# Optimization experiments

Measured on AMD Instinct MI355X. Metric: run time of the kernel, lower is better.

## Reference

```python
import numpy as np
import jax, jax.numpy as jnp
from jax import lax

D_MODEL = 1024
BATCH = 2
SEQ = 8192
DEPTH = 2

HEAD_DIM = 64
ROPE_THETA = 10000.0
RMS_EPS = 1e-6
Q_BLOCK = 128
NEG_INF = -1e30
FORCE = 1e30

POOL_WINDOWS = (2, 4, 8, 16)
POOL_GROUPS = len(POOL_WINDOWS)
POOL_GROUP_DIM = D_MODEL // 16
POOL_DIM = POOL_GROUPS * POOL_GROUP_DIM
POOL_MAXW = max(POOL_WINDOWS)

NSA_HEADS = D_MODEL // 128
NSA_KV_GROUPS = 2
NSA_HPG = NSA_HEADS // NSA_KV_GROUPS
NSA_DIM = NSA_HEADS * HEAD_DIM
NSA_KV_DIM = NSA_KV_GROUPS * HEAD_DIM
CMP_BLOCK = 32
CMP_STRIDE = 16
CMP_HIDDEN = 256
SEL_BLOCK = 64
SEL_COUNT = 16
WINDOW = 512

MOBA_HEADS = 4
MOBA_DIM = MOBA_HEADS * HEAD_DIM
MOBA_BLOCK = 256
MOBA_TOPK = 3

D_FF = ((8 * D_MODEL + 3 * 256 - 1) // (3 * 256)) * 256

IN_SIZES = (POOL_DIM, NSA_DIM, 6 * NSA_KV_DIM, 3 * NSA_HEADS, 3 * MOBA_DIM, 3 * D_MODEL)
IN_COLS = sum(IN_SIZES)


def rms_norm(x, g):
    xf = x.astype(jnp.float32)
    y = xf * lax.rsqrt(jnp.mean(xf * xf, axis=-1, keepdims=True) + RMS_EPS)
    return (y * g.astype(jnp.float32)).astype(x.dtype)


def rope_tables(seq):
    pos = jnp.arange(seq, dtype=jnp.float32)
    inv_freq = ROPE_THETA ** (-jnp.arange(0, HEAD_DIM, 2, dtype=jnp.float32) / HEAD_DIM)
    ang = pos[:, None] * inv_freq[None, :]
    return jnp.cos(ang), jnp.sin(ang)


def apply_rope(x, cos, sin):
    half = HEAD_DIM // 2
    x1, x2 = x[..., :half], x[..., half:]
    c = cos[:, None, :].astype(x.dtype)
    s = sin[:, None, :].astype(x.dtype)
    return jnp.concatenate([x1 * c - x2 * s, x2 * c + x1 * s], axis=-1)


def masked_softmax(scores, mask):
    s = jnp.where(mask, scores.astype(jnp.float32), NEG_INF)
    m = jnp.max(s, axis=-1, keepdims=True)
    p = jnp.exp(s - m) * mask
    return p / jnp.maximum(jnp.sum(p, axis=-1, keepdims=True), 1e-30)


def pool_mixer(u, pool_w, pool_scale):
    B, S, C = u.shape
    uf = u.astype(jnp.float32)
    csum = jnp.concatenate([jnp.zeros((B, POOL_MAXW, C), jnp.float32), jnp.cumsum(uf, axis=1)], axis=1)
    t = jnp.arange(S)
    pooled = []
    for gi, w in enumerate(POOL_WINDOWS):
        sl = slice(gi * POOL_GROUP_DIM, (gi + 1) * POOL_GROUP_DIM)
        total = csum[:, POOL_MAXW:POOL_MAXW + S, sl] - csum[:, POOL_MAXW - w:POOL_MAXW - w + S, sl]
        count = jnp.minimum(t + 1, w).astype(jnp.float32)
        pooled.append(total / count[None, :, None])
    d = jnp.concatenate(pooled, axis=-1) - uf
    d = d.reshape(B, S, POOL_GROUPS, POOL_GROUP_DIM)
    y = jnp.einsum("bsgc,gce->bsge", d, pool_w.astype(jnp.float32)).reshape(B, S, C)
    return (y * pool_scale.astype(jnp.float32)).astype(u.dtype)


def nsa_compress(kv, pos_emb, w1, b1, w2, b2):
    B, S, G, D = kv.shape
    n_cmp = (S - CMP_BLOCK) // CMP_STRIDE + 1
    idx = jnp.arange(n_cmp)[:, None] * CMP_STRIDE + jnp.arange(CMP_BLOCK)[None, :]
    blocks = kv[:, idx] + pos_emb[:, None, :]
    flat = blocks.transpose(0, 1, 3, 2, 4).reshape(B, n_cmp, G, CMP_BLOCK * D)
    hid = jax.nn.gelu(flat @ w1 + b1)
    return hid @ w2 + b2


def nsa_mixer(q, k_cmp, v_cmp, k_sel, v_sel, k_win, v_win, gate_logits, cmp_pos, cmp_w1, cmp_b1, cmp_w2, cmp_b2):
    B, S = q.shape[0], q.shape[1]
    G, Hg, D = NSA_KV_GROUPS, NSA_HPG, HEAD_DIM
    scale = HEAD_DIM ** -0.5
    qg = q.reshape(B, S, G, Hg, D)
    kc = nsa_compress(k_cmp, cmp_pos[0], cmp_w1[0], cmp_b1[0], cmp_w2[0], cmp_b2[0])
    vc = nsa_compress(v_cmp, cmp_pos[1], cmp_w1[1], cmp_b1[1], cmp_w2[1], cmp_b2[1])
    n_cmp = kc.shape[1]
    n_sel = S // SEL_BLOCK
    n_top = min(SEL_COUNT, n_sel)
    ratio = SEL_BLOCK // CMP_STRIDE
    overlap = CMP_BLOCK // CMP_STRIDE
    agg_w = np.convolve(np.ones(ratio), np.ones(overlap))
    pad_front = overlap - 1
    pad_back = ratio * n_sel + len(agg_w) - 1 - pad_front - n_cmp
    cmp_end = jnp.arange(n_cmp) * CMP_STRIDE + CMP_BLOCK - 1
    k_sel_blk = k_sel.transpose(0, 2, 1, 3).reshape(B, G, n_sel, SEL_BLOCK, D)
    v_sel_blk = v_sel.transpose(0, 2, 1, 3).reshape(B, G, n_sel, SEL_BLOCK, D)
    k_win_pad = jnp.pad(k_win, ((0, 0), (WINDOW, 0), (0, 0), (0, 0)))
    v_win_pad = jnp.pad(v_win, ((0, 0), (WINDOW, 0), (0, 0), (0, 0)))
    b_idx = jnp.arange(B)[:, None, None, None]
    g_idx = jnp.arange(G)[None, :, None, None]
    blk = jnp.arange(n_sel)

    def chunk(c):
        q0 = c * Q_BLOCK
        tq = q0 + jnp.arange(Q_BLOCK)
        qc = lax.dynamic_slice_in_dim(qg, q0, Q_BLOCK, axis=1)
        s_cmp = jnp.einsum("bqghd,bngd->bghqn", qc, kc) * scale
        p_cmp = masked_softmax(s_cmp, cmp_end[None, :] <= tq[:, None])
        o_cmp = jnp.einsum("bghqn,bngd->bqghd", p_cmp.astype(vc.dtype), vc)
        p_grp = jnp.sum(p_cmp, axis=2)
        p_pad = jnp.pad(p_grp, ((0, 0), (0, 0), (0, 0), (pad_front, pad_back)))
        p_slc = sum(float(agg_w[w]) * p_pad[..., w:w + ratio * n_sel:ratio] for w in range(len(agg_w)))
        cur = tq // SEL_BLOCK
        started = blk[None, :] <= cur[:, None]
        forced = (blk[None, :] == 0) | (blk[None, :] == cur[:, None]) | (blk[None, :] == cur[:, None] - 1)
        s_slc = jnp.where(forced, FORCE, jnp.where(started, p_slc, NEG_INF))
        _, sel = lax.top_k(s_slc, n_top)
        kb = k_sel_blk[b_idx, g_idx, sel].reshape(B, G, Q_BLOCK, n_top * SEL_BLOCK, D)
        vb = v_sel_blk[b_idx, g_idx, sel].reshape(B, G, Q_BLOCK, n_top * SEL_BLOCK, D)
        kpos = (sel[..., None] * SEL_BLOCK + jnp.arange(SEL_BLOCK)).reshape(B, G, Q_BLOCK, n_top * SEL_BLOCK)
        m_sel = (kpos <= tq[:, None])[:, :, None]
        s_sel = jnp.einsum("bqghd,bgqnd->bghqn", qc, kb) * scale
        p_sel = masked_softmax(s_sel, m_sel)
        o_sel = jnp.einsum("bghqn,bgqnd->bqghd", p_sel.astype(vb.dtype), vb)
        kw = lax.dynamic_slice_in_dim(k_win_pad, q0, Q_BLOCK + WINDOW, axis=1)
        vw = lax.dynamic_slice_in_dim(v_win_pad, q0, Q_BLOCK + WINDOW, axis=1)
        kpos_w = q0 - WINDOW + jnp.arange(Q_BLOCK + WINDOW)
        m_win = (kpos_w[None, :] <= tq[:, None]) & (kpos_w[None, :] > tq[:, None] - WINDOW) & (kpos_w[None, :] >= 0)
        s_win = jnp.einsum("bqghd,bkgd->bghqk", qc, kw) * scale
        p_win = masked_softmax(s_win, m_win)
        o_win = jnp.einsum("bghqk,bkgd->bqghd", p_win.astype(vw.dtype), vw)
        return o_cmp, o_sel, o_win

    o_cmp, o_sel, o_win = lax.map(chunk, jnp.arange(S // Q_BLOCK))

    def unchunk(y):
        return jnp.moveaxis(y, 0, 1).reshape(B, S, NSA_HEADS, D)

    g = jax.nn.sigmoid(gate_logits)
    out = g[..., 0:1] * unchunk(o_cmp) + g[..., 1:2] * unchunk(o_sel) + g[..., 2:3] * unchunk(o_win)
    return out.reshape(B, S, NSA_DIM)


def moba_mixer(q, k, v):
    B, S, H, D = q.shape
    scale = HEAD_DIM ** -0.5
    n_blk = -(-S // MOBA_BLOCK)
    s_pad = n_blk * MOBA_BLOCK - S
    k_pad = jnp.pad(k, ((0, 0), (0, s_pad), (0, 0), (0, 0)))
    v_pad = jnp.pad(v, ((0, 0), (0, s_pad), (0, 0), (0, 0)))
    k_blk = k_pad.reshape(B, n_blk, MOBA_BLOCK, H, D).transpose(0, 3, 1, 2, 4)
    v_blk = v_pad.reshape(B, n_blk, MOBA_BLOCK, H, D).transpose(0, 3, 1, 2, 4)
    k_mean = jnp.mean(k_blk.astype(jnp.float32), axis=3).astype(k.dtype)
    n_top = max(1, min(MOBA_TOPK, n_blk - 1))
    b_idx = jnp.arange(B)[:, None, None, None]
    h_idx = jnp.arange(H)[None, :, None, None]
    blk = jnp.arange(n_blk)

    def chunk(c):
        q0 = c * Q_BLOCK
        tq = q0 + jnp.arange(Q_BLOCK)
        own = q0 // MOBA_BLOCK
        qc = lax.dynamic_slice_in_dim(q, q0, Q_BLOCK, axis=1)
        s_gate = jnp.einsum("bqhd,bhnd->bhqn", qc, k_mean).astype(jnp.float32)
        s_gate = jnp.where(blk < own, s_gate, NEG_INF)
        _, sel = lax.top_k(s_gate, n_top)
        sel_ok = sel < own
        kb = k_blk[b_idx, h_idx, sel].reshape(B, H, Q_BLOCK, n_top * MOBA_BLOCK, D)
        vb = v_blk[b_idx, h_idx, sel].reshape(B, H, Q_BLOCK, n_top * MOBA_BLOCK, D)
        s_sel = jnp.einsum("bqhd,bhqnd->bhqn", qc, kb) * scale
        m_sel = jnp.repeat(sel_ok, MOBA_BLOCK, axis=-1)
        ko = lax.dynamic_slice_in_dim(k_pad, own * MOBA_BLOCK, MOBA_BLOCK, axis=1)
        vo = lax.dynamic_slice_in_dim(v_pad, own * MOBA_BLOCK, MOBA_BLOCK, axis=1)
        s_own = jnp.einsum("bqhd,bkhd->bhqk", qc, ko) * scale
        kpos = own * MOBA_BLOCK + jnp.arange(MOBA_BLOCK)
        m_own = jnp.broadcast_to(kpos[None, :] <= tq[:, None], (B, H, Q_BLOCK, MOBA_BLOCK))
        p = masked_softmax(jnp.concatenate([s_sel, s_own], axis=-1),
                           jnp.concatenate([m_sel, m_own], axis=-1)).astype(v.dtype)
        n_s = n_top * MOBA_BLOCK
        return (jnp.einsum("bhqn,bhqnd->bqhd", p[..., :n_s], vb)
                + jnp.einsum("bhqk,bkhd->bqhd", p[..., n_s:], vo))

    out = lax.map(chunk, jnp.arange(S // Q_BLOCK))
    return jnp.moveaxis(out, 0, 1).reshape(B, S, H * D)


def setup_inputs(seed: int = 0) -> dict:
    key = jax.random.key(seed)
    ks = jax.random.split(key, 20)
    f32 = jnp.float32

    def nrm(k, shape, s):
        return jax.random.normal(k, shape, f32) * s

    return {
        "x": nrm(ks[0], (BATCH, SEQ, D_MODEL), 1.0),
        "attn_norm": 1.0 + nrm(ks[1], (DEPTH, D_MODEL), 0.05),
        "w_in": nrm(ks[2], (DEPTH, D_MODEL, IN_COLS), D_MODEL ** -0.5),
        "b_in": nrm(ks[3], (DEPTH, IN_COLS), 0.02),
        "pool_w": nrm(ks[4], (DEPTH, POOL_GROUPS, POOL_GROUP_DIM, POOL_GROUP_DIM), POOL_GROUP_DIM ** -0.5),
        "pool_scale": 1.0 + nrm(ks[5], (DEPTH, POOL_DIM), 0.05),
        "cmp_pos": nrm(ks[6], (DEPTH, 2, CMP_BLOCK, HEAD_DIM), 0.1),
        "cmp_w1": nrm(ks[7], (DEPTH, 2, CMP_BLOCK * HEAD_DIM, CMP_HIDDEN), (CMP_BLOCK * HEAD_DIM) ** -0.5),
        "cmp_b1": nrm(ks[8], (DEPTH, 2, CMP_HIDDEN), 0.02),
        "cmp_w2": nrm(ks[9], (DEPTH, 2, CMP_HIDDEN, HEAD_DIM), CMP_HIDDEN ** -0.5),
        "cmp_b2": nrm(ks[10], (DEPTH, 2, HEAD_DIM), 0.02),
        "w_br_pool": nrm(ks[11], (DEPTH, POOL_DIM, D_MODEL), POOL_DIM ** -0.5),
        "w_br_nsa": nrm(ks[12], (DEPTH, NSA_DIM, D_MODEL), NSA_DIM ** -0.5),
        "w_br_moba": nrm(ks[13], (DEPTH, MOBA_DIM, D_MODEL), MOBA_DIM ** -0.5),
        "w_out": nrm(ks[14], (DEPTH, D_MODEL, D_MODEL), D_MODEL ** -0.5),
# ... rest of the reference not shown
```

## Files before the change

kernel.hip:

```cpp
#include <hip/hip_runtime.h>
#include <hip/hip_cooperative_groups.h>
#include <cstdio>
#include <cstdint>
#include <cmath>
namespace cg = cooperative_groups;

#define LAS __attribute__((address_space(3)))
typedef unsigned short bf16_t;
typedef short bf16x8 __attribute__((ext_vector_type(8)));
typedef short s16x4 __attribute__((ext_vector_type(4)));
typedef float f32x2 __attribute__((ext_vector_type(2)));
typedef float f32x4 __attribute__((ext_vector_type(4)));
typedef float f32x16 __attribute__((ext_vector_type(16)));
typedef unsigned u32x4 __attribute__((ext_vector_type(4)));
typedef unsigned u32x2 __attribute__((ext_vector_type(2)));
typedef __bf16 bf16x2_t __attribute__((ext_vector_type(2)));

constexpr int SEQ = 8192, BATCH = 2, MTOK = BATCH * SEQ, DM = 1024, DEPTH = 2;
constexpr int IN_COLS = 5400, NIN = 5632, DFF = 2816, NGU = 5632;
constexpr float RMS_EPS = 1e-6f;
constexpr float QSCALE = 0.125f * 1.4426950408889634f;

__device__ __forceinline__ unsigned cvtpk(float lo, float hi) { f32x2 v = {lo, hi}; bf16x2_t b = __builtin_convertvector(v, bf16x2_t); return __builtin_bit_cast(unsigned, b); }
__device__ __forceinline__ float bflo(unsigned w) { return __uint_as_float(w << 16); }
// ... 213 lines not shown
    static constexpr bool KHOOK = false;
    const float* base; float* out; bf16_t* xb; float* ssp;
    __device__ __forceinline__ void operator()(const f32x4 (&acc)[2][2][4][2], const Unit& u, int wr, int wc, int fr, int fq) const {
        asm volatile("" : "+v"(fr), "+v"(fq));
#pragma unroll
        for (int ai = 0; ai < 2; ++ai)
#pragma unroll
            for (int m = 0; m < 4; ++m) {
                const int row = u.pm * 256 + ai * 128 + wr * 64 + m * 16 + fr;
                float ss = 0.f;
#pragma unroll
                for (int bj = 0; bj < 2; ++bj) {
                    const size_t off = (size_t)row * DM + u.pn * 256 + bj * 128 + wc * 32 + 8 * fq;
                    const f32x4 v0 = acc[ai][bj][m][0] + *(const f32x4*)(base + off), v1 = acc[ai][bj][m][1] + *(const f32x4*)(base + off + 4);
                    *(f32x4*)(out + off) = v0; *(f32x4*)(out + off + 4) = v1;
                    *(u32x4*)(xb + off) = pack8(v0, v1);
                    ss += (v0[0] * v0[0] + v0[1] * v0[1]) + (v0[2] * v0[2] + v0[3] * v0[3]) + (v1[0] * v1[0] + v1[1] * v1[1]) + (v1[2] * v1[2] + v1[3] * v1[3]);
                }
                ss += __shfl_xor(ss, 16); ss += __shfl_xor(ss, 32);
                if (fq == 0) ssp[(size_t)row * 16 + u.pn * 4 + wc] = ss;
                asm volatile("" ::: "memory");
            }
    }
};
struct EpiSwiGLU {
    static constexpr bool KHOOK = false;
    const float* ssp; bf16_t* H;
    __device__ __forceinline__ void operator()(const f32x4 (&acc)[2][2][4][2], const Unit& u, int wr, int wc, int fr, int fq) const {
        asm volatile("" : "+v"(fr), "+v"(fq));
#pragma unroll
        for (int ai = 0; ai < 2; ++ai)
#pragma unroll
            for (int m = 0; m < 4; ++m) {
                const int row = u.pm * 256 + ai * 128 + wr * 64 + m * 16 + fr;
                const float rstd = row_rstd(ssp, row);
                f32x4 o[2];
#pragma unroll
                for (int n = 0; n < 2; ++n)
#pragma unroll
                    for (int e = 0; e < 4; ++e) { const float gt = acc[ai][0][m][n][e] * rstd, up = acc[ai][1][m][n][e] * rstd; o[n][e] = gt * sigmoidf_(gt) * up; }
                *(u32x4*)(H + (size_t)row * DFF + u.pn * 128 + wc * 32 + 8 * fq) = pack8(o[0], o[1]);
                asm volatile("" ::: "memory");
            }
    }
};
#ifndef ABL_NSA_SCALE
#define ABL_NSA_SCALE
#endif
#ifndef ABL_MOBA_SCALE
#define ABL_MOBA_SCALE
#endif
namespace att {
constexpr int KCS = 1040, KSLOT = 8 * KCS, VSLOT = 8192;
constexpr int L_K0 = 0, L_K1 = KSLOT, L_V0 = 2 * KSLOT, L_V1 = 2 * KSLOT + VSLOT, L_WSF = 2 * KSLOT + 2 * VSLOT, L_PS = L_WSF + 8 * 256, L_MSK = L_PS + 64 * 128 * 4,
              L_UNI = L_MSK + 1024, L_LIST = L_UNI + 64, L_END = L_LIST + 512, L_OT = L_END + 64, L_TOTAL = L_OT + 8 * 8192;
#define LBAR() asm volatile("s_waitcnt lgkmcnt(0)\n\ts_barrier" ::: "memory")
#define LWAIT() asm volatile("s_waitcnt lgkmcnt(0)" ::: "memory")
__device__ __forceinline__ int crow(int r, int hi) { return (r & 3) + 8 * (r >> 2) + 4 * hi; }
__device__ __forceinline__ float swap_other(float v, int hi) { auto rr = __builtin_amdgcn_permlane32_swap(__float_as_uint(v), __float_as_uint(v), false, false); return __uint_as_float(hi ? rr[0] : rr[1]); }
__device__ __forceinline__ void qkt(f32x16& p0, f32x16& p1, const LAS char* Ks, const bf16x8* qr, const f32x16& cinit, int r32, int hi) {
    const LAS char* kb = Ks + hi * KCS + r32 * 16;
#pragma unroll
    for (int d0 = 0; d0 < 4; ++d0) {
        const bf16x8 b0 = *(const LAS bf16x8*)(kb + d0 * 2 * KCS), b1 = *(const LAS bf16x8*)(kb + d0 * 2 * KCS + 512);
        if (d0 == 0) { p0 = __builtin_amdgcn_mfma_f32_32x32x16_bf16(b0, qr[0], cinit, 0, 0, 0); p1 = __builtin_amdgcn_mfma_f32_32x32x16_bf16(b1, qr[0], cinit, 0, 0, 0); }
        else { p0 = __builtin_amdgcn_mfma_f32_32x32x16_bf16(b0, qr[d0], p0, 0, 0, 0); p1 = __builtin_amdgcn_mfma_f32_32x32x16_bf16(b1, qr[d0], p1, 0, 0, 0); } }
}
struct VFrag { s16x4 lo[8], hi[8]; };
typedef short v4i16_t __attribute__((ext_vector_type(4)));
__device__ __forceinline__ s16x4 vtr(const LAS char* p) { return __builtin_bit_cast(s16x4, __builtin_amdgcn_ds_read_tr16_b64_v4i16((LAS v4i16_t*)p)); }
__device__ __forceinline__ void v_issue(VFrag& F, const LAS char* vp) {
#pragma unroll
    for (int d0 = 0; d0 < 2; ++d0)
#pragma unroll
        for (int ks = 0; ks < 4; ++ks) { F.lo[d0 * 4 + ks] = vtr(vp + d0 * 4096 + ks * 1024); F.hi[d0 * 4 + ks] = vtr(vp + d0 * 4096 + ks * 1024 + 512); }
}
template <bool SUM> __device__ __forceinline__ void pv(f32x16* o, f32x16& osum, VFrag& F, bf16x8 pa0, bf16x8 pa1, bf16x8 pa2, bf16x8 pa3) {
#define PK(k) (bf16x8){F.lo[k][0], F.lo[k][1], F.lo[k][2], F.lo[k][3], F.hi[k][0], F.hi[k][1], F.hi[k][2], F.hi[k][3]}
    const bf16x8 ones = {0x3F80, 0x3F80, 0x3F80, 0x3F80, 0x3F80, 0x3F80, 0x3F80, 0x3F80};
    __builtin_amdgcn_s_setprio(1);
    o[0] = __builtin_amdgcn_mfma_f32_32x32x16_bf16(pa0, PK(0), o[0], 0, 0, 0);
    o[1] = __builtin_amdgcn_mfma_f32_32x32x16_bf16(pa0, PK(4), o[1], 0, 0, 0);
    if (SUM) osum = __builtin_amdgcn_mfma_f32_32x32x16_bf16(pa0, ones, osum, 0, 0, 0);
    o[0] = __builtin_amdgcn_mfma_f32_32x32x16_bf16(pa1, PK(1), o[0], 0, 0, 0);
    o[1] = __builtin_amdgcn_mfma_f32_32x32x16_bf16(pa1, PK(5), o[1], 0, 0, 0);
    if (SUM) osum = __builtin_amdgcn_mfma_f32_32x32x16_bf16(pa1, ones, osum, 0, 0, 0);
    o[0] = __builtin_amdgcn_mfma_f32_32x32x16_bf16(pa2, PK(2), o[0], 0, 0, 0);
    o[1] = __builtin_amdgcn_mfma_f32_32x32x16_bf16(pa2, PK(6), o[1], 0, 0, 0);
    if (SUM) osum = __builtin_amdgcn_mfma_f32_32x32x16_bf16(pa2, ones, osum, 0, 0, 0);
    o[0] = __builtin_amdgcn_mfma_f32_32x32x16_bf16(pa3, PK(3), o[0], 0, 0, 0);
    o[1] = __builtin_amdgcn_mfma_f32_32x32x16_bf16(pa3, PK(7), o[1], 0, 0, 0);
    if (SUM) osum = __builtin_amdgcn_mfma_f32_32x32x16_bf16(pa3, ones, osum, 0, 0, 0);
    __builtin_amdgcn_s_setprio(0);
#undef PK
}
__device__ __forceinline__ float rowmax(const f32x16& p0, const f32x16& p1, int hi) {
    float a = __builtin_fmaxf(p0[0], p1[0]);
#pragma unroll
    for (int r = 1; r < 16; ++r) a = __builtin_fmaxf(__builtin_fmaxf(a, p0[r]), p1[r]);
    return __builtin_fmaxf(a, swap_other(a, hi));
}
struct KVRegs { u32x4 k, v; };
__device__ __forceinline__ void tile_load(KVRegs& R, const bf16_t* K, const bf16_t* V, int tid) { R.k = *(const u32x4*)(K + tid * 8); R.v = *(const u32x4*)(V + tid * 8); }
__device__ __forceinline__ void tile_store(const KVRegs& R, LAS char* Ks, LAS char* Vs, int tid) {
    const int row = tid >> 3, c = tid & 7;
    *(LAS u32x4*)(Ks + c * KCS + row * 16) = R.k;
    *(LAS u32x4*)(Vs + (c >> 2) * 4096 + (row >> 4) * 1024 + (row & 15) * 64 + (c & 3) * 16) = R.v;
}
__device__ __forceinline__ void ps_accum(const f32x16 p, int jb, LAS float* ps_row, bool writer) {
#pragma unroll
    for (int rg = 0; rg < 4; ++rg) {
        float a = 2.f * (p[4 * rg] + p[4 * rg + 1] + p[4 * rg + 2]) + p[4 * rg + 3], bq = p[4 * rg + 3];
        a += __shfl_xor(a, 1); a += __shfl_xor(a, 2); bq += __shfl_xor(bq, 1); bq += __shfl_xor(bq, 2);
        const int j = jb + 2 * rg;
        if (writer) { __hip_atomic_fetch_add(ps_row + j, a, __ATOMIC_RELAXED, __HIP_MEMORY_SCOPE_WORKGROUP); if (j + 1 < 128) __hip_atomic_fetch_add(ps_row + j + 1, bq, __ATOMIC_RELAXED, __HIP_MEMORY_SCOPE_WORKGROUP); }
    }
}
struct Ctx { LAS char* lds; LAS float* wsf; LAS float* otl; int tid, wid, lane, r32, hi, vbl; };
struct RowSt { float m, l; bool started; f32x16 negm, osum; };
__device__ __forceinline__ void rowst_init(RowSt& S) { S.m = 0.f; S.l = 0.f; S.started = false; S.negm = f32x16{}; S.osum = f32x16{}; asm volatile("" : "+v"(S.negm)); }
__device__ __forceinline__ void rowst_fixed(RowSt& S, float ref) { S.m = ref; S.l = 0.f; S.started = true; S.osum = f32x16{};
#pragma unroll
    for (int r = 0; r < 16; ++r) S.negm[r] = -ref;
    asm volatile("" : "+v"(S.negm)); }
template <int MODE, class Src, class Msk>
__device__ __forceinline__ void run_branch(const Ctx& C, int nt, const Src& src, const Msk& msk, const bf16x8* qr, RowSt& S, f32x16* o, LAS float* ps_row, bool ps_writer, KVRegs& R, bool pre, const bf16_t* nk, const bf16_t* nv) {
    const bf16_t *kp, *vp;
    if (!pre) { src(0, kp, vp); tile_load(R, kp, vp, C.tid); }
    LBAR();
    for (int it = 0; it < nt; ++it) {
        LAS char* Ks = C.lds + ((it & 1) ? L_K1 : L_K0); LAS char* Vs = C.lds + ((it & 1) ? L_V1 : L_V0);
        tile_store(R, Ks, Vs, C.tid);
        if (it + 1 < nt) { src(it + 1, kp, vp); tile_load(R, kp, vp, C.tid); } else if (nk) tile_load(R, nk, nv, C.tid);
        int klo, khi; const bool nm = msk(it, klo, khi);
        LBAR();
        const bool kill = khi < klo;
        if (!__any(!kill)) continue;
        f32x16 p0, p1; qkt(p0, p1, Ks, qr, S.negm, C.r32, C.hi);
        VFrag VF; if constexpr (MODE != 0) v_issue(VF, Vs + C.vbl);
        if (__any(nm && !kill)) {
#pragma unroll
            for (int r = 0; r < 16; ++r) { const int kv = crow(r, C.hi); if (kv < klo || kv > khi) p0[r] = -INFINITY; if (kv + 32 < klo || kv + 32 > khi) p1[r] = -INFINITY; }
        }
        if constexpr (MODE != 2) {
            float rm = rowmax(p0, p1, C.hi); if (kill) rm = -INFINITY;
            const bool first = !S.started && rm > -INFINITY, grow = first || rm > 8.0f;
            if (__any(grow)) {
                const float d = grow ? rm : 0.f, alpha = first ? 1.0f : __builtin_amdgcn_exp2f(-d);
                S.m += d; S.started = S.started || first;
#pragma unroll
                for (int r = 0; r < 16; ++r) { S.negm[r] = -S.m; p0[r] -= d; p1[r] -= d; }
                if constexpr (MODE == 0) S.l *= alpha;
                if constexpr (MODE == 1) {
                    if (C.hi == 0) C.wsf[C.r32] = alpha;
                    LWAIT();
#pragma unroll
                    for (int r = 0; r < 16; ++r) { const float f = C.wsf[crow(r, C.hi)]; o[0][r] *= f; o[1][r] *= f; S.osum[r] *= f; }
                    LWAIT();
                }
            }
        }
#pragma unroll
        for (int r = 0; r < 16; ++r) { p0[r] = __builtin_amdgcn_exp2f(p0[r]); p1[r] = __builtin_amdgcn_exp2f(p1[r]); }
        if constexpr (MODE == 0) {
            float s = 0.f;
#pragma unroll
            for (int r = 0; r < 16; ++r) s += p0[r] + p1[r];
            S.l += kill ? 0.f : s;
        }
        if constexpr (MODE == 2) {
            if (__any(kill)) {
#pragma unroll
                for (int r = 0; r < 16; ++r) { p0[r] = kill ? 0.f : p0[r]; p1[r] = kill ? 0.f : p1[r]; }
            }
            ps_accum(p0, 16 * it + C.hi, ps_row, ps_writer); ps_accum(p1, 16 * it + 8 + C.hi, ps_row, ps_writer);
        }
        if constexpr (MODE != 0) {
            u32x4 w0 = {cvtpk(p0[0], p0[1]), cvtpk(p0[2], p0[3]), cvtpk(p0[4], p0[5]), cvtpk(p0[6], p0[7])}, w1 = {cvtpk(p0[8], p0[9]), cvtpk(p0[10], p0[11]), cvtpk(p0[12], p0[13]), cvtpk(p0[14], p0[15])};
            u32x4 w2 = {cvtpk(p1[0], p1[1]), cvtpk(p1[2], p1[3]), cvtpk(p1[4], p1[5]), cvtpk(p1[6], p1[7])}, w3 = {cvtpk(p1[8], p1[9]), cvtpk(p1[10], p1[11]), cvtpk(p1[12], p1[13]), cvtpk(p1[14], p1[15])};
            if constexpr (MODE == 1) {
                if (__any(kill)) {
#pragma unroll
                    for (int e = 0; e < 4; ++e) { w0[e] = kill ? 0u : w0[e]; w1[e] = kill ? 0u : w1[e]; w2[e] = kill ? 0u : w2[e]; w3[e] = kill ? 0u : w3[e]; }
                }
            }
            pv<MODE == 1>(o, S.osum, VF, __builtin_bit_cast(bf16x8, w0), __builtin_bit_cast(bf16x8, w1), __builtin_bit_cast(bf16x8, w2), __builtin_bit_cast(bf16x8, w3));
        }
    }
}
template <bool FIRST> __device__ __forceinline__ void merge_branch_n(const Ctx& C, const f32x16* o, const f32x16& osum, float gate) {
    if (C.hi == 0) C.wsf[C.r32] = gate;
    LWAIT();
#pragma unroll
    for (int r = 0; r < 16; ++r) { const float den = osum[r], f = den > 0.f ? C.wsf[crow(r, C.hi)] * __builtin_amdgcn_rcpf(den) : 0.f;
        if (FIRST) { C.otl[r * 64] = o[0][r] * f; C.otl[(16 + r) * 64] = o[1][r] * f; }
        else { C.otl[r * 64] += o[0][r] * f; C.otl[(16 + r) * 64] += o[1][r] * f; } }
    LWAIT();
}
template <bool FIRST> __device__ __forceinline__ void merge_branch(const Ctx& C, const f32x16* o, float factor) {
    if (C.hi == 0) C.wsf[C.r32] = factor;
    LWAIT();
#pragma unroll
    for (int r = 0; r < 16; ++r) { const float f = C.wsf[crow(r, C.hi)];
        if (FIRST) { C.otl[r * 64] = o[0][r] * f; C.otl[(16 + r) * 64] = o[1][r] * f; }
        else { C.otl[r * 64] += o[0][r] * f; C.otl[(16 + r) * 64] += o[1][r] * f; } }
    LWAIT();
}
struct Bufs { const bf16_t *Qn, *KV, *Mo, *KC, *KM, *Gn; bf16_t* Abr; };
constexpr size_t KV_STRIDE = (size_t)MTOK * 128, MO_STRIDE = (size_t)MTOK * 256;

__device__ __forceinline__ void nsa_item(const Ctx& C, const Bufs& B, int b, int g, int i) {
    const int r32 = C.r32, hi = C.hi, wid = C.wid;
    const int qi = 8 * wid + (r32 >> 2), hh = r32 & 3, head = g * 4 + hh, t = 64 * i + qi, cur = i;
    const size_t bg = (size_t)(b * 2 + g) * SEQ;
    bf16x8 qr[4];
    { const bf16_t* qp = B.Qn + ((size_t)(b * 8 + head) * SEQ + t) * 64 + hi * 8;
#pragma unroll
      for (int d0 = 0; d0 < 4; ++d0) qr[d0] = *(const bf16x8*)(qp + d0 * 16); }
    const unsigned gw = *(const unsigned*)(B.Gn + ((size_t)b * SEQ + t) * 32 + head * 3 - (head & 1));
    const unsigned gw2 = *(const unsigned*)(B.Gn + ((size_t)b * SEQ + t) * 32 + head * 3 - (head & 1) + 2);
    float g0, g1, g2; if (head & 1) { g0 = bfhi(gw); g1 = bflo(gw2); g2 = bfhi(gw2); } else { g0 = bflo(gw); g1 = bfhi(gw); g2 = bflo(gw2); }
    f32x16 o[2];
    LAS float* Ps = (LAS float*)(C.lds + L_PS); LAS unsigned* Mk = (LAS unsigned*)(C.lds + L_MSK); LAS unsigned* Uni = (LAS unsigned*)(C.lds + L_UNI); LAS int* List = (LAS int*)(C.lds + L_LIST);
    const int nv = t >= 31 ? ((t - 31) >> 4) + 1 : 0;
    const int nvt = (4 * i + 3 < 511) ? 4 * i + 3 : 511, ntc = (nvt + 63) >> 6;
    const bf16_t* kc = B.KC + (size_t)(0 * 4 + b * 2 + g) * 512 * 64; const bf16_t* vc = B.KC + (size_t)(1 * 4 + b * 2 + g) * 512 * 64;
    auto srcC = [&](int it, const bf16_t*& kp, const bf16_t*& vp) { kp = kc + (size_t)it * 4096; vp = vc + (size_t)it * 4096; };
    auto mskC = [&](int it, int& klo, int& khi) { klo = 0; khi = nv - 1 - 64 * it; return khi < 63; };
    RowSt S; rowst_init(S);
    KVRegs R;
    run_branch<0>(C, ntc, srcC, mskC, qr, S, o, nullptr, false, R, false, kc, vc);
    const float lt = S.l + swap_other(S.l, hi);
    rowst_fixed(S, lt > 0.f ? S.m + __builtin_amdgcn_logf(lt) : 0.f);
    for (int e = C.tid; e < 64 * 128; e += 512) Ps[e] = 0.f;
    if (C.tid < 8) Uni[C.tid] = 0u;
    o[0] = f32x16{}; o[1] = f32x16{};
    run_branch<2>(C, ntc, srcC, mskC, qr, S, o, Ps + qi * 128, hh == 0, R, true, B.KV + 2 * KV_STRIDE + bg * 64, B.KV + 3 * KV_STRIDE + bg * 64);
    merge_branch<true>(C, o, g0);
    LBAR();
    {
        const int nf = cur == 0 ? 1 : (cur == 1 ? 2 : 3), kp_ = 16 - nf, lane = C.lane;
#pragma unroll 1
        for (int qq = 0; qq < 8; ++qq) {
            int q = 8 * wid + qq; asm volatile("" : "+s"(q)); LAS float* ps = Ps + q * 128;
            const int j0 = lane, j1 = lane + 64;
            const bool f0 = (j0 == 0 || j0 == cur || j0 == cur - 1) && j0 <= cur, f1 = (j1 == cur || j1 == cur - 1) && j1 <= cur;
            const bool va0 = j0 <= cur && !f0, va1 = j1 <= cur && !f1;
            const unsigned k0 = va0 ? __float_as_uint(ps[j0]) + 1u : 0u, k1 = va1 ? __float_as_uint(ps[j1]) + 1u : 0u;
            unsigned T = 0u;
            for (int bit = 30; bit >= 0; --bit) { const unsigned cand = T | (1u << bit); const int cnt = __popcll(__ballot(k0 >= cand)) + __popcll(__ballot(k1 >= cand)); if (cnt >= kp_) T = cand; }
            const int need = kp_ - (__popcll(__ballot(k0 > T)) + __popcll(__ballot(k1 > T)));
            const unsigned long long t0 = __ballot(k0 == T), t1 = __ballot(k1 == T), below = (1ull << lane) - 1ull;
            const int pre0 = __popcll(t0 & below), pre1 = __popcll(t0) + __popcll(t1 & below);
            const bool s0 = f0 || (k0 > 0u && (k0 > T || (k0 == T && pre0 < need))), s1 = f1 || (k1 > 0u && (k1 > T || (k1 == T && pre1 < need)));
            const unsigned long long b0 = __ballot(s0), b1 = __ballot(s1);
            if (lane == 0) { Mk[q * 4 + 0] = (unsigned)b0; Mk[q * 4 + 1] = (unsigned)(b0 >> 32); Mk[q * 4 + 2] = (unsigned)b1; Mk[q * 4 + 3] = (unsigned)(b1 >> 32);
                __hip_atomic_fetch_or(&Uni[0], (unsigned)b0, __ATOMIC_RELAXED, __HIP_MEMORY_SCOPE_WORKGROUP); __hip_atomic_fetch_or(&Uni[1], (unsigned)(b0 >> 32), __ATOMIC_RELAXED, __HIP_MEMORY_SCOPE_WORKGROUP); __hip_atomic_fetch_or(&Uni[2], (unsigned)b1, __ATOMIC_RELAXED, __HIP_MEMORY_SCOPE_WORKGROUP); __hip_atomic_fetch_or(&Uni[3], (unsigned)(b1 >> 32), __ATOMIC_RELAXED, __HIP_MEMORY_SCOPE_WORKGROUP); }
        }
    }
    LBAR();
    if (C.tid == 0) { int n = 0; for (int w = 0; w < 4; ++w) { unsigned u = Uni[w]; while (u) { const int bpos = __builtin_ctz(u); u &= u - 1; List[n++] = w * 32 + bpos; } } Uni[4] = (unsigned)n; }
    LBAR();
    {
        const int nsel = (int)Uni[4];
        const bf16_t* ks = B.KV + 2 * KV_STRIDE + bg * 64; const bf16_t* vs = B.KV + 3 * KV_STRIDE + bg * 64;
        auto srcS = [&](int it, const bf16_t*& kp, const bf16_t*& vp) { const int j = List[it]; kp = ks + (size_t)j * 4096; vp = vs + (size_t)j * 4096; };
        auto mskS = [&](int it, int& klo, int& khi) { const int j = List[it]; const unsigned w = Mk[qi * 4 + (j >> 5)]; const bool bit = (w >> (j & 31)) & 1u;
            klo = 0; khi = bit ? (j == cur ? qi : 63) : -1; return j == cur; };
        rowst_init(S); o[0] = f32x16{}; o[1] = f32x16{};
        const int tw0n = i >= 8 ? i - 8 : 0;
        run_branch<1>(C, nsel, srcS, mskS, qr, S, o, nullptr, false, R, true, B.KV + 4 * KV_STRIDE + bg * 64 + (size_t)tw0n * 4096, B.KV + 5 * KV_STRIDE + bg * 64 + (size_t)tw0n * 4096);
        merge_branch_n<false>(C, o, S.osum, g1);
    }
    {
        const int tw0 = i >= 8 ? i - 8 : 0, ntw = i - tw0 + 1;
        const bf16_t* kw = B.KV + 4 * KV_STRIDE + bg * 64; const bf16_t* vw = B.KV + 5 * KV_STRIDE + bg * 64;
        auto srcW = [&](int it, const bf16_t*& kp, const bf16_t*& vp) { kp = kw + (size_t)(tw0 + it) * 4096; vp = vw + (size_t)(tw0 + it) * 4096; };
        auto mskW = [&](int it, int& klo, int& khi) { const int tw = tw0 + it; klo = (t - 511) - 64 * tw; khi = (tw == i) ? qi : 63; return tw == i || klo > 0; };
        rowst_init(S); o[0] = f32x16{}; o[1] = f32x16{};
        run_branch<1>(C, ntw, srcW, mskW, qr, S, o, nullptr, false, R, true, nullptr, nullptr);
        merge_branch_n<false>(C, o, S.osum, g2);
    }
#pragma unroll
    for (int r = 0; r < 16; ++r) { const int qrow = crow(r, hi); bf16_t* dst = B.Abr + ((size_t)b * SEQ + 64 * i + 8 * wid + (qrow >> 2)) * DM + 256 + (g * 4 + (qrow & 3)) * 64 + r32;
        dst[0] = (bf16_t)(cvtpk(ABL_NSA_SCALE C.otl[r * 64], 0.f) & 0xffffu); dst[32] = (bf16_t)(cvtpk(ABL_NSA_SCALE C.otl[(16 + r) * 64], 0.f) & 0xffffu); }
}
__device__ __forceinline__ void moba_item(const Ctx& C, const Bufs& B, int b, int h, int qb) {
    const int r32 = C.r32, hi = C.hi, wid = C.wid, own = qb, t = 256 * qb + 32 * wid + r32;
    const size_t bh = (size_t)(b * 4 + h) * SEQ;
    bf16x8 qr[4];
    { const bf16_t* qp = B.Mo + (bh + t) * 64 + hi * 8;
#pragma unroll
      for (int d0 = 0; d0 < 4; ++d0) qr[d0] = *(const bf16x8*)(qp + d0 * 16); }
    LAS unsigned* Uni = (LAS unsigned*)(C.lds + L_UNI); LAS int* List = (LAS int*)(C.lds + L_LIST);
    LBAR();
    if (C.tid < 256) { const u32x4 kmv = *(const u32x4*)(B.KM + (size_t)(b * 4 + h) * 2048 + C.tid * 8); *(LAS u32x4*)(C.lds + L_K0 + (C.tid & 7) * KCS + (C.tid >> 3) * 16) = kmv; }
    if (C.tid == 0) Uni[0] = 0u;
    LBAR();
    unsigned sel = 0u;
    {
        f32x16 gs = f32x16{};
        const LAS char* kb = C.lds + L_K0 + hi * KCS + r32 * 16;
#pragma unroll
        for (int d0 = 0; d0 < 4; ++d0) gs = __builtin_amdgcn_mfma_f32_32x32x16_bf16(*(const LAS bf16x8*)(kb + d0 * 2 * KCS), qr[d0], gs, 0, 0, 0);
        float lo[16], hv[16];
#pragma unroll
        for (int r = 0; r < 16; ++r) { const float ownv = gs[r], oth = swap_other(ownv, hi); lo[r] = hi ? oth : ownv; hv[r] = hi ? ownv : oth; }
        unsigned taken = ~((1u << own) - 1u);
#pragma unroll
        for (int round = 0; round < 3; ++round) {
            float best = -INFINITY; int bi = 32;
#pragma unroll
            for (int n = 0; n < 32; ++n) { const int rr = (n & 3) + 4 * (n >> 3); const float v = ((n >> 2) & 1) ? hv[rr] : lo[rr]; if (!((taken >> n) & 1u) && v > best) { best = v; bi = n; } }
            if (bi < 32) { sel |= 1u << bi; taken |= 1u << bi; }
        }
// ... 138 lines not shown
    constexpr int I_A = 16 * 176, I_B = 16 * 176, I_C = 44 * 32, I_D = 16 * 32, I_E = 16 * 32, I_F = 2 * 32 * 8, I_G = 2 * 4 * 2;
    constexpr int NITEMS = I_A + I_B + I_C + I_D + I_E + I_F + I_G;
    for (int rep_ = 0; rep_ < ((DUP & 256) ? 2 : 1); ++rep_)
    for (int it = gw; it < NITEMS; it += NGW) {
        int r = it;
        if (r < I_A) { const int kb = r / 176, nb = r % 176; cvt_tile(scr, lane, 64 * kb, 32 * nb, Win, DM, [&](int k, int n) { const int o = in_orig(n); const float v = w_in[(size_t)k * IN_COLS + (o >= 0 ? o : 0)] * attn_norm[k]; return o >= 0 ? v : 0.f; }); continue; } r -= I_A;
        if (r < I_B) { const int kb = r / 176, nb = r % 176; cvt_tile(scr, lane, 64 * kb, 32 * nb, Wgu, DM, [&](int k, int n) { const int j = (n >> 8) * 128 + (n & 127); const float* s = ((n >> 7) & 1) ? w_up : w_gate; return s[(size_t)k * DFF + j] * ffn_norm[k]; }); continue; } r -= I_B;
        if (r < I_C) { const int kb = r / 32, nb = r % 32; cvt_tile(scr, lane, 64 * kb, 32 * nb, Wd, DFF, [&](int k, int n) { return w_down[(size_t)k * DM + n]; }); continue; } r -= I_C;
        if (r < I_D) { const int kb = r / 32, nb = r % 32; cvt_tile(scr, lane, 64 * kb, 32 * nb, Wout, DM, [&](int k, int n) { return w_out[(size_t)k * DM + n]; }); continue; } r -= I_D;
        if (r < I_E) { const int kb = r / 32, nb = r % 32;
            if (kb < 4) { }
            else if (kb < 12) cvt_tile(scr, lane, 64 * kb, 32 * nb, Wbr, DM, [&](int k, int n) { return w_br_nsa[(size_t)(k - 256) * DM + n]; });
            else cvt_tile(scr, lane, 64 * kb, 32 * nb, Wbr, DM, [&](int k, int n) { return w_br_moba[(size_t)(k - 768) * DM + n]; });
            continue; } r -= I_E;
        if (r < I_F) { const int kv = r >> 8, kb = (r >> 3) & 31, nb = r & 7; const float* w1 = cmp_w1 + (size_t)kv * 2048 * 256;
            cvt_tile(scr, lane, 64 * kb, 32 * nb, W1t + (size_t)kv * 256 * 2048, 2048, [&](int k, int n) { const int pos = k & 63, d = kv == 0 ? dint(pos) : pos; return w1[(size_t)((k & ~63) + d) * 256 + n]; }); continue; } r -= I_F;
        { const int kv = r >> 3, kb = (r >> 1) & 3, nb = r & 1; const float* w2 = cmp_w2 + (size_t)kv * 256 * 64;
            cvt_tile(scr, lane, 64 * kb, 32 * nb, W2t + (size_t)kv * 64 * 256, 256, [&](int k, int n) { return w2[(size_t)k * 64 + (kv == 0 ? dint(n) : n)]; }); }
    }
    const int gt = gw * 64 + lane, NGT = NGW * 64;
    for (int c = gt; c < NIN; c += NGT) { const int o = in_orig(c); bin[c] = o >= 0 ? b_in[o] : 0.f; }
    for (int idx = gt; idx < 32 * 512; idx += NGT) { const int c = idx >> 9, e = idx & 511, kv = e >> 8, n = e & 255; const float* w1 = cmp_w1 + (size_t)kv * 2048 * 256 + (size_t)(64 * c) * 256 + n; const float* pe = cmp_pos + (size_t)kv * 2048 + 64 * c;
        float s = c == 0 ? cmp_b1[kv * 256 + n] : 0.f;
#pragma unroll 16
        for (int k = 0; k < 64; ++k) s += pe[k] * w1[(size_t)k * 256];
        cb1[idx] = s; }
    for (int idx = gt; idx < 256 * DM; idx += NGT) { const int k = idx >> 10, n = idx & 1023, g64 = k & ~63; float s = 0.f;
#pragma unroll 16
        for (int j = 0; j < 64; ++j) s += pool_w[k * 64 + j] * pool_scale[g64 + j] * w_br_pool[(size_t)(g64 + j) * DM + n];
        Wbr[(size_t)n * DM + k] = (bf16_t)(cvtpk(s, 0.f) & 0xffffu); }
    for (int e = gt; e < 128; e += NGT) { const int kv = e >> 6, n = e & 63; cb2[e] = cmp_b2[kv * 64 + (kv == 0 ? dint(n) : n)]; }
    if (l == 0) {
        float* tab = (float*)(ws + WS_TAB);
        for (int e = gt; e < SEQ * 32; e += NGT) { const int t = e >> 5, f = e & 31; const float inv = powf(10000.0f, -(float)(2 * f) / 64.0f); const float ang = (float)t * inv;
            const double ad = (double)ang, kq = rint(ad * 0.15915494309189535); double rr = fma(-kq, 6.283185307179586, ad); rr = fma(-kq, 2.4492935982947064e-16, rr);
            const float rf = (float)rr; tab[2 * e] = __cosf(rf); tab[2 * e + 1] = __sinf(rf); }
        const float* x = a->in[0]; bf16_t* xb = (bf16_t*)(ws + WS_XB); float* ssp = (float*)(ws + WS_SSP);
        for (int m0 = 2 * gw; m0 < MTOK; m0 += 2 * NGW) { f32x4 v[2][4]; float s[2] = {0.f, 0.f};
#pragma unroll
            for (int q = 0; q < 2; ++q) { const f32x4* xr = (const f32x4*)(x + (size_t)(m0 + q) * DM) + lane;
#pragma unroll
                for (int j = 0; j < 4; ++j) v[q][j] = xr[64 * j]; }
#pragma unroll
            for (int q = 0; q < 2; ++q) {
#pragma unroll
                for (int j = 0; j < 4; ++j) s[q] += (v[q][j][0] * v[q][j][0] + v[q][j][1] * v[q][j][1]) + (v[q][j][2] * v[q][j][2] + v[q][j][3] * v[q][j][3]);
#pragma unroll
                for (int o = 1; o < 64; o <<= 1) s[q] += __shfl_xor(s[q], o);
                u32x2* o8 = (u32x2*)(xb + (size_t)(m0 + q) * DM) + lane;
#pragma unroll
                for (int j = 0; j < 4; ++j) o8[64 * j] = (u32x2){cvtpk(v[q][j][0], v[q][j][1]), cvtpk(v[q][j][2], v[q][j][3])};
                if (lane < 16) ssp[(size_t)(m0 + q) * 16 + lane] = lane == 0 ? s[q] : 0.f; } }
        int* order = (int*)(ws + WS_ORDER);
        if (gt < 768) { auto cost = [](int id) { return id < 512 ? 9 * (id & 127) + 80 : 32 * ((id - 512) & 31) + 32; }; const int mc = cost(gt); int rk = 0;
            for (int j = 0; j < 768; ++j) { const int cj = cost(j); rk += (cj > mc || (cj == mc && j < gt)) ? 1 : 0; }
            order[rk] = gt; }
    }
}
__device__ __forceinline__ float gelu_tanh(float x) { const float u = 0.7978845608028654f * (x + 0.044715f * x * x * x); const float th = 1.f - 2.f * __builtin_amdgcn_rcpf(1.f + __expf(2.f * u)); return 0.5f * x * (1.f + th); }
__device__ __forceinline__ void phase2(ArgsP a, LAS unsigned char* lds, int tid, int lane, int wave, int G) {
    unsigned char* ws = a->ws;
    const bf16_t* KV = (const bf16_t*)(ws + WS_KV); const bf16_t* W1t = (const bf16_t*)(ws + WS_W + OFF_W1); const bf16_t* W2t = (const bf16_t*)(ws + WS_W + OFF_W2);
    const float* cb1 = (const float*)(ws + WS_W + OFF_CB1); const float* cb2 = (const float*)(ws + WS_W + OFF_CB2);
    bf16_t* KC = (bf16_t*)(ws + WS_KC);
    LAS bf16_t* hid = (LAS bf16_t*)lds;
    const int arow = lane & 15, kq = lane >> 4;
    for (int task = blockIdx.x; task < 256; task += G) {
        const int kv = task >> 7, bgi = (task >> 5) & 3, nt = task & 31;
        const bf16_t* src = KV + (size_t)kv * att::KV_STRIDE + (size_t)bgi * SEQ * 64;
        const int nrow = 16 * nt + arow, neff = nrow < 510 ? nrow : 510;
        const bf16_t* ap = src + (size_t)neff * 1024 + kq * 8;
        const bf16_t* bp0 = W1t + (size_t)kv * 256 * 2048 + (size_t)(32 * wave + arow) * 2048 + kq * 8; const bf16_t* bp1 = bp0 + 16 * 2048;
        f32x4 c0 = {0.f, 0.f, 0.f, 0.f}, c1 = {0.f, 0.f, 0.f, 0.f};
#pragma unroll 8
        for (int ks = 0; ks < 64; ++ks) { const bf16x8 av = *(const bf16x8*)(ap + ks * 32), b0 = *(const bf16x8*)(bp0 + ks * 32), b1 = *(const bf16x8*)(bp1 + ks * 32);
            c0 = __builtin_amdgcn_mfma_f32_16x16x32_bf16(av, b0, c0, 0, 0, 0); c1 = __builtin_amdgcn_mfma_f32_16x16x32_bf16(av, b1, c1, 0, 0, 0); }
        { const int col0 = 32 * wave + arow; float bb0 = 0.f, bb1 = 0.f;
#pragma unroll 8
          for (int c = 0; c < 32; ++c) { bb0 += cb1[c * 512 + kv * 256 + col0]; bb1 += cb1[c * 512 + kv * 256 + col0 + 16]; }
#pragma unroll
          for (int j = 0; j < 4; ++j) { const int row = kq * 4 + j; hid[row * 264 + col0] = (bf16_t)(cvtpk(gelu_tanh(c0[j] + bb0), 0.f) & 0xffffu); hid[row * 264 + col0 + 16] = (bf16_t)(cvtpk(gelu_tanh(c1[j] + bb1), 0.f) & 0xffffu); } }
        LBAR();
        if (wave < 4) {
            const bf16_t* bp = W2t + (size_t)kv * 64 * 256 + (size_t)(16 * wave + arow) * 256 + kq * 8; f32x4 c = {0.f, 0.f, 0.f, 0.f};
#pragma unroll
            for (int ks = 0; ks < 8; ++ks) { const bf16x8 av = *(const LAS bf16x8*)(hid + arow * 264 + kq * 8 + ks * 32), bv = *(const bf16x8*)(bp + ks * 32); c = __builtin_amdgcn_mfma_f32_16x16x32_bf16(av, bv, c, 0, 0, 0); }
            const int col = 16 * wave + arow; const float bb = cb2[kv * 64 + col];
#pragma unroll
            for (int j = 0; j < 4; ++j) { const int n = 16 * nt + kq * 4 + j; KC[((size_t)(kv * 4 + bgi) * 512 + n) * 64 + col] = n < 511 ? (bf16_t)(cvtpk(c[j] + bb, 0.f) & 0xffffu) : (bf16_t)0; }
        }
        LBAR();
    }
    const int gt = blockIdx.x * 512 + tid, NGT = G * 512;
    { const bf16_t* MoK = (const bf16_t*)(ws + WS_MO) + att::MO_STRIDE; bf16_t* KM = (bf16_t*)(ws + WS_KM); LAS float* part = (LAS float*)(lds + 16384);
      for (int blk = blockIdx.x; blk < 256; blk += G) { const bf16_t* p = MoK + ((size_t)blk * 256 + 32 * wave) * 64 + lane; float s = 0.f;
#pragma unroll
          for (int r = 0; r < 32; ++r) s += __uint_as_float((unsigned)p[(size_t)r * 64] << 16);
          part[wave * 64 + lane] = s;
          LBAR();
          if (wave == 0) { float t = 0.f;
#pragma unroll
              for (int w = 0; w < 8; ++w) t += part[w * 64 + lane];
              KM[(size_t)blk * 64 + lane] = (bf16_t)(cvtpk(t * (1.0f / 256.0f), 0.f) & 0xffffu); }
          LBAR(); } }
    { const bf16_t* U = (const bf16_t*)(ws + WS_U); bf16_t* Abr = (bf16_t*)(ws + WS_XB);
      for (int e = gt; e < MTOK * 32; e += NGT) { const int row = e >> 5, c8 = e & 31, s = row & (SEQ - 1), w = 2 << (c8 >> 3), cnt = (s + 1 < w) ? s + 1 : w;
          float acc[8] = {0.f, 0.f, 0.f, 0.f, 0.f, 0.f, 0.f, 0.f}; u32x4 v0 = {0u, 0u, 0u, 0u};
#pragma unroll
          for (int i0 = 0; i0 < 16; i0 += 8) { if (i0 >= cnt) break; u32x4 v[8];
// ... 99 lines not shown
```

Baseline: 2.509 ms.

## Process two KV tiles per barrier in attention loop and refine task ordering

The attention branch loop now stages two KV tiles per iteration into a four-slot LDS ring, with two register sets in flight. This halves the number of block-wide barriers and deepens prefetch. The LDS map is reorganised so the score-accumulation buffer aliases the output tile area, and the compressed-branch merge is moved after the selection pass so that area is free first. The task scheduling cost model is rewritten to better reflect per-task work, and the ranking is computed wave-parallel. The cost is higher register pressure from the second KVRegs and a larger LDS footprint.

```diff
diff --git a/kernel.hip b/kernel.hip
--- a/kernel.hip
+++ b/kernel.hip
@@ -289,8 +289,9 @@
 #endif
 namespace att {
 constexpr int KCS = 1040, KSLOT = 8 * KCS, VSLOT = 8192;
-constexpr int L_K0 = 0, L_K1 = KSLOT, L_V0 = 2 * KSLOT, L_V1 = 2 * KSLOT + VSLOT, L_WSF = 2 * KSLOT + 2 * VSLOT, L_PS = L_WSF + 8 * 256, L_MSK = L_PS + 64 * 128 * 4,
-              L_UNI = L_MSK + 1024, L_LIST = L_UNI + 64, L_END = L_LIST + 512, L_OT = L_END + 64, L_TOTAL = L_OT + 8 * 8192;
+constexpr int L_K0 = 0, L_V0 = 4 * KSLOT, L_WSF = 4 * KSLOT + 4 * VSLOT, L_MSK = L_WSF + 8 * 256, L_UNI = L_MSK + 1024, L_LIST = L_UNI + 64, L_END = L_LIST + 512,
+              L_PS = L_END + 64, L_OT = L_PS, L_TOTAL = L_OT + 8 * 8192;
+static_assert(L_TOTAL <= 147456 - 64, "attention LDS map");
 #define LBAR() asm volatile("s_waitcnt lgkmcnt(0)\n\ts_barrier" ::: "memory")
 #define LWAIT() asm volatile("s_waitcnt lgkmcnt(0)" ::: "memory")
 __device__ __forceinline__ int crow(int r, int hi) { return (r & 3) + 8 * (r >> 2) + 4 * hi; }
@@ -361,18 +362,13 @@
     for (int r = 0; r < 16; ++r) S.negm[r] = -ref;
     asm volatile("" : "+v"(S.negm)); }
 template <int MODE, class Src, class Msk>
-__device__ __forceinline__ void run_branch(const Ctx& C, int nt, const Src& src, const Msk& msk, const bf16x8* qr, RowSt& S, f32x16* o, LAS float* ps_row, bool ps_writer, KVRegs& R, bool pre, const bf16_t* nk, const bf16_t* nv) {
-    const bf16_t *kp, *vp;
-    if (!pre) { src(0, kp, vp); tile_load(R, kp, vp, C.tid); }
-    LBAR();
-    for (int it = 0; it < nt; ++it) {
-        LAS char* Ks = C.lds + ((it & 1) ? L_K1 : L_K0); LAS char* Vs = C.lds + ((it & 1) ? L_V1 : L_V0);
-        tile_store(R, Ks, Vs, C.tid);
-        if (it + 1 < nt) { src(it + 1, kp, vp); tile_load(R, kp, vp, C.tid); } else if (nk) tile_load(R, nk, nv, C.tid);
-        int klo, khi; const bool nm = msk(it, klo, khi);
-        LBAR();
+__device__ __forceinline__ void run_branch(const Ctx& C, int nt, const Src& src, const Msk& msk, const bf16x8* qr, RowSt& S, f32x16* o, LAS float* ps_row, bool ps_writer, KVRegs& R0, bool pre, const bf16_t* nk, const bf16_t* nv) {
+    KVRegs R1; const bf16_t *kp, *vp;
+    if (!pre) { src(0, kp, vp); tile_load(R0, kp, vp, C.tid); }
+    if (nt > 1) { src(1, kp, vp); tile_load(R1, kp, vp, C.tid); }
+    auto compute = [&](int it, const LAS char* Ks, const LAS char* Vs, int klo, int khi, bool nm) {
         const bool kill = khi < klo;
-        if (!__any(!kill)) continue;
+        if (!__any(!kill)) return;
         f32x16 p0, p1; qkt(p0, p1, Ks, qr, S.negm, C.r32, C.hi);
         VFrag VF; if constexpr (MODE != 0) v_issue(VF, Vs + C.vbl);
         if (__any(nm && !kill)) {
@@ -423,6 +419,19 @@
             }
             pv<MODE == 1>(o, S.osum, VF, __builtin_bit_cast(bf16x8, w0), __builtin_bit_cast(bf16x8, w1), __builtin_bit_cast(bf16x8, w2), __builtin_bit_cast(bf16x8, w3));
         }
+    };
+    LBAR();
+    for (int it = 0; it < nt; it += 2) {
+        const int p = (it >> 1) & 1; const bool two = it + 1 < nt;
+        LAS char* KsA = C.lds + L_K0 + (2 * p) * KSLOT; LAS char* VsA = C.lds + L_V0 + (2 * p) * VSLOT;
+        LAS char* KsB = KsA + KSLOT; LAS char* VsB = VsA + VSLOT;
+        tile_store(R0, KsA, VsA, C.tid); if (two) tile_store(R1, KsB, VsB, C.tid);
+        if (it + 2 < nt) { src(it + 2, kp, vp); tile_load(R0, kp, vp, C.tid); } else if (nk) tile_load(R0, nk, nv, C.tid);
+        if (it + 3 < nt) { src(it + 3, kp, vp); tile_load(R1, kp, vp, C.tid); }
+        int kloA, khiA, kloB = 0, khiB = -1; const bool nmA = msk(it, kloA, khiA); bool nmB = false; if (two) nmB = msk(it + 1, kloB, khiB);
+        LBAR();
+        compute(it, KsA, VsA, kloA, khiA, nmA);
+        if (two) compute(it + 1, KsB, VsB, kloB, khiB, nmB);
     }
 }
 template <bool FIRST> __device__ __forceinline__ void merge_branch_n(const Ctx& C, const f32x16* o, const f32x16& osum, float gate) {
@@ -473,7 +482,6 @@
     if (C.tid < 8) Uni[C.tid] = 0u;
     o[0] = f32x16{}; o[1] = f32x16{};
     run_branch<2>(C, ntc, srcC, mskC, qr, S, o, Ps + qi * 128, hh == 0, R, true, B.KV + 2 * KV_STRIDE + bg * 64, B.KV + 3 * KV_STRIDE + bg * 64);
-    merge_branch<true>(C, o, g0);
     LBAR();
     {
         const int nf = cur == 0 ? 1 : (cur == 1 ? 2 : 3), kp_ = 16 - nf, lane = C.lane;
@@ -498,6 +506,7 @@
     LBAR();
     if (C.tid == 0) { int n = 0; for (int w = 0; w < 4; ++w) { unsigned u = Uni[w]; while (u) { const int bpos = __builtin_ctz(u); u &= u - 1; List[n++] = w * 32 + bpos; } } Uni[4] = (unsigned)n; }
     LBAR();
+    merge_branch<true>(C, o, g0);
     {
         const int nsel = (int)Uni[4];
         const bf16_t* ks = B.KV + 2 * KV_STRIDE + bg * 64; const bf16_t* vs = B.KV + 3 * KV_STRIDE + bg * 64;
@@ -742,9 +751,12 @@
                 for (int j = 0; j < 4; ++j) o8[64 * j] = (u32x2){cvtpk(v[q][j][0], v[q][j][1]), cvtpk(v[q][j][2], v[q][j][3])};
                 if (lane < 16) ssp[(size_t)(m0 + q) * 16 + lane] = lane == 0 ? s[q] : 0.f; } }
         int* order = (int*)(ws + WS_ORDER);
-        if (gt < 768) { auto cost = [](int id) { return id < 512 ? 9 * (id & 127) + 80 : 32 * ((id - 512) & 31) + 32; }; const int mc = cost(gt); int rk = 0;
-            for (int j = 0; j < 768; ++j) { const int cj = cost(j); rk += (cj > mc || (cj == mc && j < gt)) ? 1 : 0; }
-            order[rk] = gt; }
+        auto cost = [](int id) { if (id < 512) { const int i = id & 127; return 10 * ((i + 1) + ((i < 8 ? i : 8) + 1) + 10) + 16 * ((4 * i + 3 + 63) >> 6); } const int qb = (id - 512) & 31; return 7 * (4 * qb + 3) + 50; };
+        for (int id = gw; id < 768; id += NGW) { const int mc = cost(id); int rk = 0;
+            for (int j = lane; j < 768; j += 64) { const int cj = cost(j); rk += (cj > mc || (cj == mc && j < id)) ? 1 : 0; }
+#pragma unroll
+            for (int o = 1; o < 64; o <<= 1) rk += __shfl_xor(rk, o);
+            if (lane == 0) order[rk] = id; }
     }
 }
 __device__ __forceinline__ float gelu_tanh(float x) { const float u = 0.7978845608028654f * (x + 0.044715f * x * x * x); const float th = 1.f - 2.f * __builtin_amdgcn_rcpf(1.f + __expf(2.f * u)); return 0.5f * x * (1.f + th); }
```

After: 2.465 ms. Within noise of the previous version (-1.7%).
